# Kernel optimization log

Measured on AMD Instinct MI355X. Metric: run time of the kernel, lower is better.

## Reference

```python
"""Bidirectional hybrid encoder trunk: 4 interleaved layers with sandwich RMSNorm.

Layer i uses token mixer (i mod 2): even layers run a bidirectional Griffin
recurrent block (centred width-4 depthwise conv + forward and backward RG-LRU
scans with separate gate / decay parameters, summed, GeLU-gated), odd layers
run bidirectional grouped-query attention with per-head RMS-normalised q/k and
2-D axial rotary positions, swept in 128-query blocks. Every layer is followed
by a dense SwiGLU FFN. 16 learned meta tokens are prepended before layer 0 and
dropped at the end.

Inputs:  x (BATCH, SEQ, D_MODEL) float32 plus parameters (see setup_inputs).
Output:  (BATCH, SEQ, D_MODEL).
"""
import jax, jax.numpy as jnp
from jax import lax

D_MODEL = 1024
BATCH = 8
SEQ = 8192
DEPTH = 4

N_MIXERS = 2
N_LRU_LAYERS = (DEPTH + N_MIXERS - 1) // N_MIXERS
N_ATTN_LAYERS = DEPTH // N_MIXERS
N_META = 16
GRID_W = 64
RMS_EPS = 1e-6

D_RNN = D_MODEL
LRU_BLOCKS = 8
LRU_BLOCK_W = D_RNN // LRU_BLOCKS
CONV_W = 4
CONV_PAD_LEFT = 2
LRU_C = 8.0

HEAD_DIM = 128
N_HEADS = D_MODEL // HEAD_DIM
N_KV_HEADS = 2
GQA_GROUP = N_HEADS // N_KV_HEADS
ROPE_AXIS_DIM = HEAD_DIM // 2
ROPE_PAIRS = ROPE_AXIS_DIM // 2
ROPE_THETA = 10000.0
Q_BLOCK = 128
QKV_DIM = (N_HEADS + 2 * N_KV_HEADS) * HEAD_DIM

D_FF = -(-(8 * D_MODEL) // (3 * 256)) * 256


def _rmsnorm(x, g):
    xf = x.astype(jnp.float32)
    y = xf * lax.rsqrt(jnp.mean(xf * xf, axis=-1, keepdims=True) + RMS_EPS)
    return (y * g.astype(jnp.float32)).astype(x.dtype)


def _linear_scan(a, b):
    def combine(left, right):
        a_l, b_l = left
        a_r, b_r = right
        return a_l * a_r, a_r * b_l + b_r
    _, h = lax.associative_scan(combine, (a, b), axis=1)
    return h


def _rglru_direction(u, gate_w, gate_b, lam):
    B, L, _ = u.shape
    ub = u.reshape(B, L, LRU_BLOCKS, LRU_BLOCK_W)
    g = jnp.einsum('blnc,gncd->gblnd', ub, gate_w).reshape(2, B, L, D_RNN)
    g = jax.nn.sigmoid(g.astype(jnp.float32) + gate_b.astype(jnp.float32)[:, None, None, :])
    r, i = g[0], g[1]
    log_a = -LRU_C * r * jax.nn.softplus(-lam.astype(jnp.float32))
    a = jnp.exp(log_a)
    b = jnp.sqrt(-jnp.expm1(2.0 * log_a)) * (i * u.astype(jnp.float32))
    return _linear_scan(a, b)


def _rglru_mixer(h, w_in, conv_w, conv_b, gate_w, gate_b, lam, w_out):
    L = h.shape[1]
    proj = h @ w_in
    y_branch = jax.nn.gelu(proj[..., :D_RNN])
    x_branch = proj[..., D_RNN:]
    xp = jnp.pad(x_branch, ((0, 0), (CONV_PAD_LEFT, CONV_W - 1 - CONV_PAD_LEFT), (0, 0)))
    xc = conv_b
    for k in range(CONV_W):
        xc = xc + xp[:, k:k + L] * conv_w[k]
    fwd = _rglru_direction(xc, gate_w[0], gate_b[0], lam[0])
    bwd = jnp.flip(_rglru_direction(jnp.flip(xc, axis=1), gate_w[1], gate_b[1], lam[1]), axis=1)
    rec = (fwd + bwd).astype(h.dtype)
    return (rec * y_branch) @ w_out


def _axial_rope_angles(n_tokens):
    rows = n_tokens // GRID_W
    inv_freq = ROPE_THETA ** (-jnp.arange(0, ROPE_AXIS_DIM, 2, dtype=jnp.float32) / ROPE_AXIS_DIM)
    ang_r = jnp.arange(rows, dtype=jnp.float32)[:, None] * inv_freq
    ang_c = jnp.arange(GRID_W, dtype=jnp.float32)[:, None] * inv_freq
    ang = jnp.stack([jnp.broadcast_to(ang_r[:, None, :], (rows, GRID_W, ROPE_PAIRS)),
                     jnp.broadcast_to(ang_c[None, :, :], (rows, GRID_W, ROPE_PAIRS))], axis=2)
    ang = ang.reshape(rows * GRID_W, 2, ROPE_PAIRS)
    ang = jnp.concatenate([jnp.zeros((N_META, 2, ROPE_PAIRS), jnp.float32), ang], axis=0)
    return jnp.cos(ang), jnp.sin(ang)


def _apply_rope(x, cos, sin):
    xs = x.reshape(*x.shape[:-1], 2, 2, ROPE_PAIRS)
    x1, x2 = xs[..., 0, :], xs[..., 1, :]
    c = cos.astype(x.dtype)[None, :, None]
    s = sin.astype(x.dtype)[None, :, None]
    out = jnp.stack([x1 * c - x2 * s, x2 * c + x1 * s], axis=-2)
    return out.reshape(x.shape)


def _attn_block(qb, k, v):
    s = jnp.einsum('bqkgd,bskd->bkgqs', qb, k).astype(jnp.float32)
    p = jax.nn.softmax(s, axis=-1).astype(v.dtype)
    return jnp.einsum('bkgqs,bskd->bqkgd', p, v)


def _attention_mixer(h, w_qkv, q_gain, k_gain, w_out, cos, sin):
    B, L, _ = h.shape
    qkv = h @ w_qkv
    q = qkv[..., :N_HEADS * HEAD_DIM].reshape(B, L, N_HEADS, HEAD_DIM)
    k = qkv[..., N_HEADS * HEAD_DIM:(N_HEADS + N_KV_HEADS) * HEAD_DIM].reshape(B, L, N_KV_HEADS, HEAD_DIM)
    v = qkv[..., (N_HEADS + N_KV_HEADS) * HEAD_DIM:].reshape(B, L, N_KV_HEADS, HEAD_DIM)
    q = _apply_rope(_rmsnorm(q, q_gain), cos, sin) * (HEAD_DIM ** -0.5)
    k = _apply_rope(_rmsnorm(k, k_gain), cos, sin)
    q = q.reshape(B, L, N_KV_HEADS, GQA_GROUP, HEAD_DIM)
    out_meta = _attn_block(q[:, :N_META], k, v)
    n_blk = (L - N_META) // Q_BLOCK
    q_real = q[:, N_META:].reshape(B, n_blk, Q_BLOCK, N_KV_HEADS, GQA_GROUP, HEAD_DIM)
    q_real = q_real.transpose(1, 0, 2, 3, 4, 5)
    out_real = lax.map(lambda qb: _attn_block(qb, k, v), q_real)
    out_real = out_real.transpose(1, 0, 2, 3, 4, 5).reshape(B, L - N_META, N_KV_HEADS, GQA_GROUP, HEAD_DIM)
    o = jnp.concatenate([out_meta, out_real], axis=1).reshape(B, L, N_HEADS * HEAD_DIM)
    return o @ w_out


def _swiglu(h, w_in, w_out):
    gu = h @ w_in
    return (jax.nn.silu(gu[..., :D_FF]) * gu[..., D_FF:]) @ w_out


def setup_inputs(seed: int = 0) -> dict:
    key = jax.random.key(seed)
    ks = jax.random.split(key, 18)
    f32 = jnp.float32
    nrm = lambda k, shape, fan_in: jax.random.normal(k, shape, f32) * (fan_in ** -0.5)
    x = jax.random.normal(ks[0], (BATCH, SEQ, D_MODEL), f32)
    meta_tokens = jax.random.normal(ks[1], (N_META, D_MODEL), f32)
    norm_gains = 1.0 + 0.02 * jax.random.normal(ks[2], (DEPTH, 4, D_MODEL), f32)
    lru_w_in = nrm(ks[3], (N_LRU_LAYERS, D_MODEL, 2 * D_RNN), D_MODEL)
    lru_conv_w = nrm(ks[4], (N_LRU_LAYERS, CONV_W, D_RNN), CONV_W)
    lru_conv_b = 0.01 * jax.random.normal(ks[5], (N_LRU_LAYERS, D_RNN), f32)
    lru_gate_w = nrm(ks[6], (N_LRU_LAYERS, 2, 2, LRU_BLOCKS, LRU_BLOCK_W, LRU_BLOCK_W), LRU_BLOCK_W)
    lru_gate_b = 0.01 * jax.random.normal(ks[7], (N_LRU_LAYERS, 2, 2, D_RNN), f32)
    a_c = jax.random.uniform(ks[8], (N_LRU_LAYERS, 2, D_RNN), f32, 0.9, 0.999)
    s = a_c ** (1.0 / LRU_C)
    lru_lambda = jnp.log(s) - jnp.log1p(-s)
    lru_w_out = nrm(ks[9], (N_LRU_LAYERS, D_RNN, D_MODEL), D_RNN)
    attn_w_qkv = nrm(ks[10], (N_ATTN_LAYERS, D_MODEL, QKV_DIM), D_MODEL)
    attn_q_gain = 1.0 + 0.02 * jax.random.normal(ks[11], (N_ATTN_LAYERS, HEAD_DIM), f32)
    attn_k_gain = 1.0 + 0.02 * jax.random.normal(ks[12], (N_ATTN_LAYERS, HEAD_DIM), f32)
    attn_w_out = nrm(ks[13], (N_ATTN_LAYERS, N_HEADS * HEAD_DIM, D_MODEL), N_HEADS * HEAD_DIM)
    ffn_w_in = nrm(ks[14], (DEPTH, D_MODEL, 2 * D_FF), D_MODEL)
    ffn_w_out = nrm(ks[15], (DEPTH, D_FF, D_MODEL), D_FF)
    return {"x": x, "meta_tokens": meta_tokens, "norm_gains": norm_gains,
            "lru_w_in": lru_w_in, "lru_conv_w": lru_conv_w, "lru_conv_b": lru_conv_b,
            "lru_gate_w": lru_gate_w, "lru_gate_b": lru_gate_b, "lru_lambda": lru_lambda,
            "lru_w_out": lru_w_out, "attn_w_qkv": attn_w_qkv, "attn_q_gain": attn_q_gain,
            "attn_k_gain": attn_k_gain, "attn_w_out": attn_w_out,
            "ffn_w_in": ffn_w_in, "ffn_w_out": ffn_w_out}


def reference(x, meta_tokens, norm_gains, lru_w_in, lru_conv_w, lru_conv_b, lru_gate_w,
              lru_gate_b, lru_lambda, lru_w_out, attn_w_qkv, attn_q_gain, attn_k_gain,
              attn_w_out, ffn_w_in, ffn_w_out):
    B, S, _ = x.shape
    meta = jnp.broadcast_to(meta_tokens.astype(x.dtype)[None], (B, N_META, D_MODEL))
    h = jnp.concatenate([meta, x], axis=1)
    cos, sin = _axial_rope_angles(S)
    for layer in range(DEPTH):
        g = norm_gains[layer]
        slot = layer // N_MIXERS
        u = _rmsnorm(h, g[0])
        if layer % N_MIXERS == 0:
            m = _rglru_mixer(u, lru_w_in[slot], lru_conv_w[slot], lru_conv_b[slot],
                             lru_gate_w[slot], lru_gate_b[slot], lru_lambda[slot], lru_w_out[slot])
        else:
            m = _attention_mixer(u, attn_w_qkv[slot], attn_q_gain[slot], attn_k_gain[slot],
                                 attn_w_out[slot], cos, sin)
        h = h + _rmsnorm(m, g[1])
        u = _rmsnorm(h, g[2])
        h = h + _rmsnorm(_swiglu(u, ffn_w_in[layer], ffn_w_out[layer]), g[3])
    return h[:, N_META:]
```

## Files before the change

kernel.hip:

```cpp
#include <hip/hip_runtime.h>
#include <hip/hip_bf16.h>
#include <hip/hip_cooperative_groups.h>
#include <cstdio>
#include <cstdint>
#include <cmath>
namespace cg = cooperative_groups;

#define PG8_ROWS_VALID 65664
namespace pg8 {
#define PG8_LAS __attribute__((address_space(3)))
typedef unsigned short bf16_t;
typedef short bf16x8 __attribute__((ext_vector_type(8)));
typedef float f32x4 __attribute__((ext_vector_type(4)));
typedef unsigned u32x4 __attribute__((ext_vector_type(4)));
constexpr int BM = 256, BK = 64, HALF = 128, HTB = HALF * BK * 2  , STAGE_BYTES = 8 * HTB, NXCD = 8, WGM = 8;

__host__ __device__ __forceinline__ int lds_byte(int r, int c) { const int st = (r >> 4) * 2 + (c >> 5), rr = r & 15, cc = c & 31, ob = rr * 64 + cc * 2; return st * 1024 + (ob ^ (((ob >> 9) & 1) << 5)); }
__host__ __device__ __forceinline__ void stage_rc(int b, int& R, int& C) { const int st = b / 1024, sb = b % 1024, swz = sb ^ (((sb >> 9) & 1) << 5); R = (st >> 1) * 16 + swz / 64; C = (st & 1) * 32 + (swz % 64) / 2; }
__host__ __device__ __forceinline__ int perm32(int rho) { const int n = rho >> 4, i = rho & 15; return 8 * (i >> 2) + 4 * n + (i & 3); }

struct Unit { int pm, pn, k0, nt, part; };
struct Gemm { const bf16_t* A; const bf16_t* Bt; int M, N, K; };

struct StaticOrder {
// ... 210 lines not shown
  float ps = 0; for (int r = 0; r < 16; ++r) ps += p0[r]; for (int r = 0; r < 16; ++r) ps += p1[r];
  { auto rr = __builtin_amdgcn_permlane32_swap(__float_as_uint(ps), __float_as_uint(ps), false, false);
    ps = __uint_as_float(rr[0]) + __uint_as_float(rr[1]); }
  l_reg = l_reg * alpha + ps;
#define PK4(P, BASE, OUT) do { unsigned a0 = cvtpk(P[BASE + 0], P[BASE + 1]), a1 = cvtpk(P[BASE + 2], P[BASE + 3]);   \
    unsigned b0 = cvtpk(P[BASE + 4], P[BASE + 5]), b1 = cvtpk(P[BASE + 6], P[BASE + 7]);                              \
    auto r0 = __builtin_amdgcn_permlane32_swap(a0, b0, false, false); auto r1 = __builtin_amdgcn_permlane32_swap(a1, b1, false, false); \
    u32x4 w = {r0[0], r1[0], r0[1], r1[1]}; OUT = *reinterpret_cast<bf16x8*>(&w); } while (0)
  PK4(p0, 0, pa0); PK4(p0, 8, pa1); PK4(p1, 0, pa2); PK4(p1, 8, pa3);
#undef PK4
}
__device__ __forceinline__ void qkt(f32x16& p0, f32x16& p1, const bf16* Ks, const bf16x8* qr, int r32, int hi) {
  p0 = f32x16{}; p1 = f32x16{};
  for (int d0 = 0; d0 < 8; ++d0) { int cb = (d0 * 16 + hi * 8) * 2;
    bf16x8 b0 = *reinterpret_cast<const bf16x8*>((const char*)Ks + KSWZ(r32, cb));
    bf16x8 b1 = *reinterpret_cast<const bf16x8*>((const char*)Ks + KSWZ(32 + r32, cb));
    p0 = __builtin_amdgcn_mfma_f32_32x32x16_bf16(b0, qr[d0], p0, 0, 0, 0);
    p1 = __builtin_amdgcn_mfma_f32_32x32x16_bf16(b1, qr[d0], p1, 0, 0, 0); }
}
__device__ __forceinline__ int v_st(int k, int c) { const int kk = (k & ~0xC) | ((k & 4) << 1) | ((k & 8) >> 1); return ((kk >> 3) * 4 + (c >> 5)) * 512 + ((kk & 7) * 32 + (c & 31)) * 2; }
__device__ __forceinline__ int v_rd_base(int lane) { return ((lane & 3) << 3) | (((lane >> 2) & 3) << 6) | (((lane >> 4) & 1) << 5) | (((lane >> 5) & 1) << 8); }
constexpr int v_rd_off(int d0, int ks, int half) { return d0 * 512 + ks * 4096 + half * 2048; }
template <int OFF> __device__ __forceinline__ s16x4 tr_read(int vb) {
  s16x4 r; asm volatile("ds_read_b64_tr_b16 %0, %1 offset:%2" : "=&v"(r) : "v"(vb), "i"(OFF) : "memory"); return r;
}
template <int D0> __device__ __forceinline__ void pv_one(f32x16& od, int vb, bf16x8 pa0, bf16x8 pa1, bf16x8 pa2, bf16x8 pa3) {
  const s16x4 l0 = tr_read<v_rd_off(D0, 0, 0)>(vb), h0 = tr_read<v_rd_off(D0, 0, 1)>(vb), l1 = tr_read<v_rd_off(D0, 1, 0)>(vb), h1 = tr_read<v_rd_off(D0, 1, 1)>(vb);
  const s16x4 l2 = tr_read<v_rd_off(D0, 2, 0)>(vb), h2 = tr_read<v_rd_off(D0, 2, 1)>(vb), l3 = tr_read<v_rd_off(D0, 3, 0)>(vb), h3 = tr_read<v_rd_off(D0, 3, 1)>(vb);
  asm volatile("s_waitcnt lgkmcnt(0)" ::: "memory"); SBAR();
#define PK(L, H) (bf16x8){L[0], L[1], L[2], L[3], H[0], H[1], H[2], H[3]}
  od = __builtin_amdgcn_mfma_f32_32x32x16_bf16(pa0, PK(l0, h0), od, 0, 0, 0);
  od = __builtin_amdgcn_mfma_f32_32x32x16_bf16(pa1, PK(l1, h1), od, 0, 0, 0);
  od = __builtin_amdgcn_mfma_f32_32x32x16_bf16(pa2, PK(l2, h2), od, 0, 0, 0);
  od = __builtin_amdgcn_mfma_f32_32x32x16_bf16(pa3, PK(l3, h3), od, 0, 0, 0);
#undef PK
}
__device__ __forceinline__ void pv_d0(f32x16* o, int vb, bf16x8 pa0, bf16x8 pa1, bf16x8 pa2, bf16x8 pa3) {
  pv_one<0>(o[0], vb, pa0, pa1, pa2, pa3); pv_one<1>(o[1], vb, pa0, pa1, pa2, pa3); pv_one<2>(o[2], vb, pa0, pa1, pa2, pa3); pv_one<3>(o[3], vb, pa0, pa1, pa2, pa3);
}

struct AttSlot { bf16x8 vs0, vs1, ks0, ks1; };
struct AttCarry { bf16x8 qr[8]; AttSlot s[2]; };
__device__ __forceinline__ void att_preload(AttCarry& cy, const bf16* Qrow, const bf16* Kh, const bf16* Vh) {
  const int tid = threadIdx.x, sr = tid >> 4, sc = (tid & 15) * 8;
#pragma unroll
  for (int d0 = 0; d0 < 8; ++d0) cy.qr[d0] = ld8(Qrow + d0 * 16);
#pragma unroll
  for (int i = 0; i < 2; ++i) { const int k0 = i * KVBLK;
    cy.s[i].vs0 = ld8(&Vh[(long)(k0 + sr) * LDK + sc]); cy.s[i].vs1 = ld8(&Vh[(long)(k0 + 32 + sr) * LDK + sc]);
    cy.s[i].ks0 = ld8(&Kh[(long)(k0 + sr) * LDK + sc]); cy.s[i].ks1 = ld8(&Kh[(long)(k0 + 32 + sr) * LDK + sc]); }
}
template <bool PARTIAL, bool FIXED>
__device__ __forceinline__ void attn_unit(const bf16* __restrict__ Qrow, const bf16* __restrict__ Kh, const bf16* __restrict__ Vh,
                                          bf16* __restrict__ Ob, int NT, bool mask_last, float* __restrict__ PO, char* lds) {
  AttCarry cy;
  int tid_ = threadIdx.x; asm volatile("" : "+v"(tid_));
  const int tid = tid_, wid = tid >> 6, lane = tid & 63, r32 = lane & 31, hi = lane >> 5;
  bf16* V_lds = (bf16*)lds; bf16* K_lds = (bf16*)(lds + 3 * SHM_V);
  float* ws = (float*)(lds + 3 * SHM_V + 3 * SHM_K) + wid * 64; float* li_l = ws; float* al_l = ws + 32;
  float m_reg = FIXED ? 0.f : -1e30f, l_reg = 0; f32x16 o[4] = {}; bf16x8 (&qr)[8] = cy.qr;
  const bf16* Qw = Qrow;
  const int sr = tid >> 4, sc = (tid & 15) * 8, vst0 = v_st(sr, sc), vst1 = v_st(32 + sr, sc);
  const int vb0 = (int)(uintptr_t)V_lds + v_rd_base(lane);
  AttSlot (&sr_)[2] = cy.s;
#define SLOAD(i, k0) do { sr_[i].vs0 = ld8(&Vh[(long)((k0) + sr) * LDK + sc]); sr_[i].vs1 = ld8(&Vh[(long)((k0) + 32 + sr) * LDK + sc]); \
    sr_[i].ks0 = ld8(&Kh[(long)((k0) + sr) * LDK + sc]); sr_[i].ks1 = ld8(&Kh[(long)((k0) + 32 + sr) * LDK + sc]); } while (0)
#define SLOADP(i, Kp, Vp, k0) do { sr_[i].vs0 = ld8(&(Vp)[(long)((k0) + sr) * LDK + sc]); sr_[i].vs1 = ld8(&(Vp)[(long)((k0) + 32 + sr) * LDK + sc]); \
    sr_[i].ks0 = ld8(&(Kp)[(long)((k0) + sr) * LDK + sc]); sr_[i].ks1 = ld8(&(Kp)[(long)((k0) + 32 + sr) * LDK + sc]); } while (0)
#define SWRITE(b, i) do { *(bf16x8*)((char*)V_lds + (b) * SHM_V + vst0) = sr_[i].vs0;          \
    *(bf16x8*)((char*)V_lds + (b) * SHM_V + vst1) = sr_[i].vs1; int kc = sc * 2;               \
    *(bf16x8*)((char*)K_lds + (b) * SHM_K + KSWZ(sr, kc)) = sr_[i].ks0;                       \
    *(bf16x8*)((char*)K_lds + (b) * SHM_K + KSWZ(32 + sr, kc)) = sr_[i].ks1; } while (0)
#define SWAIT() asm volatile("s_waitcnt vmcnt(4)" ::: "memory")
#define RESC(a) do { if (__any((a) < 1.f)) { if (hi == 0) al_l[r32] = (a); asm volatile("s_waitcnt lgkmcnt(0)" ::: "memory"); \
    for (int d = 0; d < 4; ++d) for (int r = 0; r < 16; ++r) o[d][r] *= al_l[crow(r, hi)]; } } while (0)
  f32x16 pA0, pA1, pB0, pB1; float mnA, mnB, alA, alB; bf16x8 pa0, pa1, pa2, pa3;
  int bp = 0, bc = 1, bn = 2;
#pragma unroll
  for (int d0 = 0; d0 < 8; ++d0) qr[d0] = ld8(Qw + d0 * 16);
  SLOAD(0, 0); SLOAD(1, KVBLK);
  SWRITE(0, 0); __syncthreads();
  qkt(pA0, pA1, K_lds, qr, r32, hi);
  SLOAD(0, 2 * KVBLK); SBAR();
  if constexpr (FIXED) { partialSM_fixed(pA0); alA = 1.f; } else partialSM(pA0, pA1, m_reg, mnA, alA);
  SWAIT(); SWRITE(1, 1);
#define ROT3() do { const int t_ = bp; bp = bc; bc = bn; bn = t_; } while (0)
  int j = 1;
  for (; j + 2 < NT; j += 2) {
    __syncthreads();
    SBAR(); qkt(pB0, pB1, (bf16*)((char*)K_lds + bc * SHM_K), qr, r32, hi);
    finishSM(pA0, pA1, alA, l_reg, pa0, pa1, pa2, pa3); SBAR();
    SLOAD(1, (j + 2) * KVBLK); SBAR();
    pv_d0(o, vb0 + bp * (int)SHM_V, pa0, pa1, pa2, pa3);
    if constexpr (FIXED) { partialSM_fixed(pB0); alB = 1.f; } else { partialSM(pB0, pB1, m_reg, mnB, alB); RESC(alB); }
    SWAIT(); SWRITE(bn, 0);
    ROT3();
    __syncthreads();
    SBAR(); qkt(pA0, pA1, (bf16*)((char*)K_lds + bc * SHM_K), qr, r32, hi);
    finishSM(pB0, pB1, alB, l_reg, pa0, pa1, pa2, pa3); SBAR();
    SLOAD(0, (j + 3) * KVBLK); SBAR();
    pv_d0(o, vb0 + bp * (int)SHM_V, pa0, pa1, pa2, pa3);
    if constexpr (FIXED) { partialSM_fixed(pA0); alA = 1.f; } else { partialSM(pA0, pA1, m_reg, mnA, alA); RESC(alA); }
    SWAIT(); SWRITE(bn, 1);
    ROT3();
  }
  {
    __syncthreads();
    SBAR(); qkt(pB0, pB1, (bf16*)((char*)K_lds + bc * SHM_K), qr, r32, hi);
    finishSM(pA0, pA1, alA, l_reg, pa0, pa1, pa2, pa3); SBAR();
    pv_d0(o, vb0 + bp * (int)SHM_V, pa0, pa1, pa2, pa3);
    if constexpr (FIXED) { partialSM_fixed(pB0); alB = 1.f; } else { partialSM(pB0, pB1, m_reg, mnB, alB); RESC(alB); }
    SWRITE(bn, 0);
    ROT3();
    __syncthreads();
    SBAR(); qkt(pA0, pA1, (bf16*)((char*)K_lds + bc * SHM_K), qr, r32, hi);
    if (mask_last) {
      asm volatile("; masked tail tile" ::: "memory");
      const float NEG = -INFINITY;
#pragma unroll
      for (int r = 8; r < 16; ++r) pA0[r] = NEG;
#pragma unroll
      for (int r = 0; r < 16; ++r) pA1[r] = NEG;
    }
    finishSM(pB0, pB1, alB, l_reg, pa0, pa1, pa2, pa3); SBAR();
    pv_d0(o, vb0 + bp * (int)SHM_V, pa0, pa1, pa2, pa3);
    if constexpr (FIXED) { partialSM_fixed(pA0); alA = 1.f; } else { partialSM(pA0, pA1, m_reg, mnA, alA); RESC(alA); }
    ROT3();
  }
#undef ROT3
  SBAR(); finishSM(pA0, pA1, alA, l_reg, pa0, pa1, pa2, pa3); SBAR();
  pv_d0(o, vb0 + bp * (int)SHM_V, pa0, pa1, pa2, pa3);
  if (PARTIAL) {
    if (wid < 2) { float* po = PO + (wid * QBLK) * 128;
#pragma unroll
      for (int r = 0; r < 16; ++r) { const int orow = crow(r, hi);
#pragma unroll
        for (int d0 = 0; d0 < 4; ++d0) po[orow * 128 + d0 * 32 + r32] = o[d0][r]; }
      if (hi == 0) { PO[8192 + (wid * QBLK + r32) * 2] = m_reg; PO[8192 + (wid * QBLK + r32) * 2 + 1] = l_reg; } }
    __syncthreads();
    return;
  }
  if (hi == 0) li_l[r32] = l_reg; asm volatile("s_waitcnt lgkmcnt(0)" ::: "memory");
  float rli[16];
#pragma unroll
  for (int r = 0; r < 16; ++r) rli[r] = __builtin_amdgcn_rcpf(li_l[crow(r, hi)]);
  __syncthreads();
  unsigned short* stg = (unsigned short*)(lds + wid * 8192);
#pragma unroll
  for (int r = 0; r < 16; ++r) { const int orow = crow(r, hi);
#pragma unroll
    for (int d0 = 0; d0 < 4; ++d0) { const float v = o[d0][r] * rli[r]; stg[orow * 128 + d0 * 32 + r32] = (unsigned short)(cvtpk(v, v) & 0xffffu); } }
  asm volatile("s_waitcnt lgkmcnt(0)" ::: "memory");
#pragma unroll
  for (int it = 0; it < 8; ++it) { const int row = it * 4 + (lane >> 4), c16 = lane & 15;
    const bf16x8 v = *reinterpret_cast<const bf16x8*>((const char*)stg + row * 256 + c16 * 16);
    *reinterpret_cast<bf16x8*>(Ob + (long)(wid * QBLK + row) * LDO + c16 * 8) = v; }
  __syncthreads();
#undef SLOAD
#undef SLOADP
#undef SWRITE
#undef SWAIT
#undef RESC
}
#undef KSWZ
#undef SBAR
}

#define LAS __attribute__((address_space(3)))
typedef unsigned short bf16raw;
typedef short bf16x8 __attribute__((ext_vector_type(8)));
typedef float f32x4 __attribute__((ext_vector_type(4)));
typedef float f32x2 __attribute__((ext_vector_type(2)));
typedef unsigned u32x4 __attribute__((ext_vector_type(4)));
typedef unsigned u32x2 __attribute__((ext_vector_type(2)));

constexpr int DM = 1024, NB = 8, SEQ = 8192, NMETA = 16, LTOK = SEQ + NMETA, MTOK = NB * LTOK, MPAD = 65792;
constexpr int DFF = 2816, QKVD = 1536, NTHREADS = 512;
constexpr float RMS_EPS = 1e-6f;
constexpr int LDS_BYTES = 147456;
static_assert(MPAD % 256 == 0 && MPAD >= MTOK + 128, "row padding");
constexpr size_t WS_H = 0;
constexpr size_t WS_U = WS_H + (size_t)MPAD * DM * 4;
constexpr size_t WS_BIG = WS_U + (size_t)MPAD * DM * 2;
constexpr size_t WS_MB = WS_BIG + (size_t)MPAD * DFF * 2;
constexpr size_t WS_W = WS_MB + (size_t)MPAD * DM * 2;
constexpr size_t WO_LRU_IN = 0, WO_LRU_OUT = WO_LRU_IN + 2ul * 2048 * 1024, WO_GATE = WO_LRU_OUT + 2ul * 1024 * 1024, WO_QKV = WO_GATE + 64ul * 128 * 128,
                 WO_AO = WO_QKV + 2ul * 1536 * 1024, WO_F1 = WO_AO + 2ul * 1024 * 1024, WO_F2 = WO_F1 + 4ul * 5632 * 1024, WO_END = WO_F2 + 4ul * 1024 * 2816;
constexpr int LT = 48, NCHUNK = LTOK / LT;
static_assert(NCHUNK * LT == LTOK, "chunking");
constexpr size_t WS_SUM = WS_W + WO_END * 2;
constexpr size_t WS_CARRY = WS_SUM + (size_t)NB * NCHUNK * 2 * 1024 * 8;
constexpr size_t WS_ROPE = WS_CARRY + (size_t)NB * NCHUNK * 2 * 1024 * 4;
constexpr size_t WS_CTL = WS_ROPE + 128 * 32 * 8;
constexpr size_t WS_TAILP = WS_CTL + 16384;
constexpr size_t WS_END = WS_TAILP + 4ul * 128 * 1024 * 4;
constexpr int MREG = 65536, TAIL_S = 4;
constexpr int LDS_MISC = 147200;

__device__ __forceinline__ unsigned cvt_pk(float lo, float hi) { unsigned r; asm volatile("v_cvt_pk_bf16_f32 %0, %1, %2" : "=v"(r) : "v"(lo), "v"(hi)); return r; }
__device__ __forceinline__ float bf_lo(unsigned w) { return __uint_as_float(w << 16); }
__device__ __forceinline__ float bf_hi(unsigned w) { return __uint_as_float(w & 0xffff0000u); }
__device__ __forceinline__ float wave_sum(float v) {
#pragma unroll
    for (int o = 1; o < 64; o <<= 1) v += __shfl_xor(v, o);
    return v;
}
__device__ __forceinline__ float sigmoidf_fast(float x) { return __builtin_amdgcn_rcpf(1.0f + __builtin_amdgcn_exp2f(-1.4426950408889634f * x)); }
__device__ __forceinline__ float gelu_tanh(float x) {
    const float z = x * (1.0f + 0.044715f * x * x) * (2.0f * 0.7978845608028654f);
// ... 361 lines not shown
        LDS_BAR();
        f32x4 acc[3][2][2];
#pragma unroll
        for (int mt = 0; mt < 3; ++mt)
#pragma unroll
            for (int g = 0; g < 2; ++g)
#pragma unroll
                for (int nt = 0; nt < 2; ++nt) acc[mt][g][nt] = (f32x4){0.f, 0.f, 0.f, 0.f};
#pragma unroll
        for (int ks = 0; ks < 4; ++ks) {
#pragma unroll
            for (int mt = 0; mt < 3; ++mt) { const bf16x8 af = *(const LAS bf16x8*)(XCB + (mt * 16 + fr) * 272 + (ks * 32 + fq * 8) * 2);
#pragma unroll
                for (int g = 0; g < 2; ++g)
#pragma unroll
                    for (int nt = 0; nt < 2; ++nt) acc[mt][g][nt] = __builtin_amdgcn_mfma_f32_16x16x32_bf16(af, w.f[g][nt][ks], acc[mt][g][nt], 0, 0, 0); } }
#pragma unroll
        for (int nt = 0; nt < 2; ++nt) { const int ch = cq * 32 + nt * 16 + fr;
            const float nbr = -1.4426950408889634f * cc.br[nt], nbi = -1.4426950408889634f * cc.bi[nt], k8 = cc.k8[nt];
#pragma unroll
            for (int mt = 0; mt < 3; ++mt)
#pragma unroll
                for (int ip = 0; ip < 4; ip += 2) { const int tk = mt * 16 + fq * 4 + ip;
                    const f32x2 xr2 = (f32x2){acc[mt][0][nt][ip], acc[mt][0][nt][ip + 1]}, xi2 = (f32x2){acc[mt][1][nt][ip], acc[mt][1][nt][ip + 1]};
                    const f32x2 tr = xr2 * (-1.4426950408889634f) + nbr, ti = xi2 * (-1.4426950408889634f) + nbi;
                    f32x2 er, ei; er.x = __builtin_amdgcn_exp2f(tr.x); er.y = __builtin_amdgcn_exp2f(tr.y); ei.x = __builtin_amdgcn_exp2f(ti.x); ei.y = __builtin_amdgcn_exp2f(ti.y);
                    er = er + 1.0f; ei = ei + 1.0f;
                    f32x2 r, ig; r.x = __builtin_amdgcn_rcpf(er.x); r.y = __builtin_amdgcn_rcpf(er.y); ig.x = __builtin_amdgcn_rcpf(ei.x); ig.y = __builtin_amdgcn_rcpf(ei.y);
                    const f32x2 la = r * k8;
                    f32x2 a; a.x = __builtin_amdgcn_exp2f(la.x); a.y = __builtin_amdgcn_exp2f(la.y);
                    const f32x2 y = 1.0f - a * a;
                    f32x2 sq; sq.x = __builtin_amdgcn_sqrtf(y.x); sq.y = __builtin_amdgcn_sqrtf(y.y);
                    const f32x2 xc2 = (f32x2){XCF[tk * 128 + ch], XCF[(tk + 1) * 128 + ch]};
                    const f32x2 bb = sq * ig * xc2;
                    acc[mt][0][nt][ip] = a.x; acc[mt][0][nt][ip + 1] = a.y; acc[mt][1][nt][ip] = bb.x; acc[mt][1][nt][ip + 1] = bb.y; } }
        if (dir) lru_scan<FINAL, true>(acc, HF, SUMS, sbase, hin0, hin1, cq, fr, fq, lane);
        else     lru_scan<FINAL, false>(acc, HF, SUMS, sbase, hin0, hin1, cq, fr, fq, lane);
        if (FINAL) {
            const u32x4 yv0 = (pr < 24) ? *(const u32x4*)(Y + (row0 + 2 * pr) * DM + n * 128 + cgp * 8) : (u32x4){0u, 0u, 0u, 0u};
            const u32x4 yv1 = (pr < 24) ? *(const u32x4*)(Y + (row0 + 2 * pr + 1) * DM + n * 128 + cgp * 8) : (u32x4){0u, 0u, 0u, 0u};
            LDS_BAR();
            if (pr < 24) {
#pragma unroll
                for (int j = 0; j < 2; ++j) { const int t = 2 * pr + j; const u32x4 yv = j ? yv1 : yv0;
                    const LAS float* hf = HF + t * AB_RS + cgp * 8; const LAS float* hb = HF + AB_PL + t * AB_RS + cgp * 8;
                    const f32x4 f0 = *(const LAS f32x4*)hf, f1 = *(const LAS f32x4*)(hf + 4), b0 = *(const LAS f32x4*)hb, b1 = *(const LAS f32x4*)(hb + 4);
                    const f32x4 z0 = (f0 + b0) * (f32x4){bf_lo(yv.x), bf_hi(yv.x), bf_lo(yv.y), bf_hi(yv.y)}, z1 = (f1 + b1) * (f32x4){bf_lo(yv.z), bf_hi(yv.z), bf_lo(yv.w), bf_hi(yv.w)};
                    u32x4 o; o.x = cvt_pk(z0[0], z0[1]); o.y = cvt_pk(z0[2], z0[3]); o.z = cvt_pk(z1[0], z1[1]); o.w = cvt_pk(z1[2], z1[3]);
                    *(u32x4*)(Y + (row0 + t) * DM + n * 128 + cgp * 8) = o; } }
        }
        LDS_BAR();
    }
}
__device__ __forceinline__ void lru_carry(const f32x2* SUMS, float* CARRY, int G, int bid, int wid, int lane) {
    if (wid != 0) return;
    for (int gt = bid * 64 + lane; gt < NB * 2 * DM; gt += G * 64) { const int b = gt >> 11, sd = (gt >> 10) & 1, gch = gt & 1023;
        float h = 0.f;
        if (sd == 0) {
#pragma unroll 19
            for (int c = 0; c < NCHUNK; ++c) { const size_t i = ((size_t)(b * NCHUNK + c) * 2 + sd) * DM + gch; CARRY[i] = h; const f32x2 s = SUMS[i]; h = s.x * h + s.y; } }
        else {
#pragma unroll 19
            for (int c = NCHUNK - 1; c >= 0; --c) { const size_t i = ((size_t)(b * NCHUNK + c) * 2 + sd) * DM + gch; CARRY[i] = h; const f32x2 s = SUMS[i]; h = s.x * h + s.y; } }
    }
}

typedef unsigned v4u __attribute__((ext_vector_type(4)));
#define XB_TMO      128
#define XB_XCNT(j)  (256  + 64 * (j))
#define XB_XSUB(j)  (1280 + 64 * (j))
#define XB_XGEN(j)  (2304 + 64 * (j))
#define XB_TOP      3328
#define XB_TOPGEN   3392
#define XCD_BAR_WORDS 3456
#define XB_SPIN_CAP (1u << 18)

__device__ __forceinline__ unsigned xb_ld(unsigned* p)              { return __hip_atomic_load(p, __ATOMIC_RELAXED, __HIP_MEMORY_SCOPE_AGENT); }
__device__ __forceinline__ unsigned xb_add(unsigned* p, unsigned v) { return __hip_atomic_fetch_add(p, v, __ATOMIC_RELAXED, __HIP_MEMORY_SCOPE_AGENT); }
__device__ __forceinline__ unsigned xb_xcc_id() { return (unsigned)__builtin_amdgcn_s_getreg((3 << 11) | 20) & 0xFu; }
#define XB_SPIN(cond, bar) do { unsigned _sp = 0; while (cond) { __builtin_amdgcn_s_sleep(1); \
    if ((++_sp & 255u) == 0u) { if (xb_ld(&(bar)[XB_TMO])) break; if (_sp > XB_SPIN_CAP) { atomicAdd(&(bar)[XB_TMO], 1u); break; } } } } while (0)

struct XcdBarrier {
    unsigned* bar; unsigned x;
    volatile LAS unsigned* st;
};

__device__ __forceinline__ XcdBarrier xcd_barrier_post(unsigned* bar, volatile LAS unsigned* st) {
    XcdBarrier b; b.bar = bar; b.x = xb_xcc_id(); b.st = st;
    if (threadIdx.x == 0) (void)xb_add(&bar[XB_XCNT(b.x)], 1u);
    return b;
}
__device__ __forceinline__ void xcd_barrier_complete(unsigned* bar, unsigned x, unsigned& nloc, unsigned& nx) {
    const unsigned G = gridDim.x * gridDim.y * gridDim.z;
    unsigned sum, cnt, mine, sp = 0u;
    for (;;) {
        sum = 0u; cnt = 0u; mine = 0u;
#pragma unroll
        for (unsigned j = 0; j < 16; ++j) { const unsigned c = xb_ld(&bar[XB_XCNT(j)]); sum += c; cnt += (c > 0u) ? 1u : 0u; mine = (j == x) ? c : mine; }
        if (sum == G) break;
        __builtin_amdgcn_s_sleep(1);
        if ((++sp & 255u) == 0u) { if (xb_ld(&bar[XB_TMO])) break; if (sp > XB_SPIN_CAP) { atomicAdd(&bar[XB_TMO], 1u); break; } }
    }
    nloc = mine > 0u ? mine : 1u; nx = cnt > 0u ? cnt : 1u;
}

__device__ __forceinline__ void xcd_barrier(const XcdBarrier& b) {
    asm volatile("s_waitcnt vmcnt(0)" ::: "memory");
    __syncthreads();
    if (threadIdx.x == 0) {
        unsigned* bar = b.bar;
        __builtin_amdgcn_s_waitcnt(0);
        unsigned nloc = b.st[0], nx = b.st[1];
        if (nloc == 0u) { xcd_barrier_complete(bar, b.x, nloc, nx); b.st[0] = nloc; b.st[1] = nx; }
        const unsigned old = xb_add(&bar[XB_XSUB(b.x)], 1u);
        const unsigned gen = old / nloc;
// ... 25 lines not shown
#else
#define GEMM_RUN(EPI, Aptr, Bptr, Nn, Kk, Eobj) GEMM_RUN_S(EPI, Aptr, Bptr, Nn, Kk, Eobj, true, 1)
#define GEMM_RUN_T(EPI, Aptr, Bptr, Nn, Kk, Eobj, TAIL) GEMM_RUN_S(EPI, Aptr, Bptr, Nn, Kk, Eobj, TAIL, 1)
#define GEMM_RUN_S(EPI, Aptr, Bptr, Nn, Kk, Eobj, TAIL, SPL) do { pg8::Gemm g_{(const pg8::bf16_t*)(Aptr), (const pg8::bf16_t*)(Bptr), MPAD, (Nn), (Kk)}; int bid_ = blockIdx.x; asm volatile("" : "+s"(bid_)); int G_ = gridDim.x; asm volatile("" : "+s"(G_)); pg8::StaticOrder S_; S_.init(MPAD, (Nn), (Kk), G_, bid_, (TAIL), (SPL)); \
    pg8::gemm_phase<EPI, pg8::StaticOrder, EPI::ALIGN, true>((PG8_LAS unsigned char*)lds, g_, S_, (Eobj)); } while (0)
#endif

__global__ void __launch_bounds__(NTHREADS, 2) mega_fwd(Args args) {
    extern __shared__ __attribute__((aligned(16))) unsigned char lds[];
    cg::grid_group grid = cg::this_grid();
#define FRESH() int tid = threadIdx.x; asm volatile("" : "+v"(tid)); int bid = blockIdx.x; asm volatile("" : "+s"(bid)); int G = gridDim.x; asm volatile("" : "+s"(G)); const int NGW = G * 8; \
    const int lane = tid & 63, wid = __builtin_amdgcn_readfirstlane(tid >> 6), gw = bid * 8 + wid; (void)lane; (void)gw; (void)NGW
    unsigned char* ws = args.ws;
    const float* x = args.in[0]; const float* meta = args.in[1]; const float* gains = args.in[2];
    bf16raw* OB0 = (bf16raw*)(ws + WS_H); float* RS0 = (float*)(ws + WS_H + (size_t)MPAD * DM * 2); bf16raw* U0 = (bf16raw*)(ws + WS_U);
    bf16raw* BIG0 = (bf16raw*)(ws + WS_BIG); bf16raw* MB0 = (bf16raw*)(ws + WS_MB);
    bf16raw* Wb0 = (bf16raw*)(ws + WS_W); f32x2* SUMS = (f32x2*)(ws + WS_SUM); float* CARRY = (float*)(ws + WS_CARRY); f32x2* ROPE = (f32x2*)(ws + WS_ROPE);

    {
        FRESH();
        LAS float* scr = (LAS float*)((LAS unsigned char*)lds + wid * 16384);
        bf16raw* OB = OB0; float* RS = RS0; bf16raw* U = U0; bf16raw* Wb = Wb0;
        convert_group(args.in[3], 1024, 2048, 2, Wb + WO_LRU_IN, 0, gains, 8 * DM, scr, gw, NGW, lane);
        convert_group(args.in[9], 1024, 1024, 2, Wb + WO_LRU_OUT, 0, nullptr, 0, scr, gw, NGW, lane);
        convert_group(args.in[6], 128, 128, 64, Wb + WO_GATE, 0, nullptr, 0, scr, gw, NGW, lane);
        convert_group(args.in[10], 1024, 1536, 2, Wb + WO_QKV, 2, gains + 4 * DM, 8 * DM, scr, gw, NGW, lane);
        convert_group(args.in[13], 1024, 1024, 2, Wb + WO_AO, 0, nullptr, 0, scr, gw, NGW, lane);
        convert_group(args.in[14], 1024, 5632, 4, Wb + WO_F1, 1, gains + 2 * DM, 4 * DM, scr, gw, NGW, lane);
        convert_group(args.in[15], 2816, 1024, 4, Wb + WO_F2, 0, nullptr, 0, scr, gw, NGW, lane);
        for (int i = bid * NTHREADS + tid; i < 128 * 32; i += G * NTHREADS) { const int pos = i >> 5, p = i & 31;
            const float inv_freq = (float)exp(-(double)p * (9.210340371976184 / 32.0));
            const float ang = (float)pos * inv_freq;
            double rev = (double)ang * 0.15915494309189535; rev -= floor(rev);
            ROPE[i] = (f32x2){__builtin_amdgcn_cosf((float)rev), __builtin_amdgcn_sinf((float)rev)}; }
        resid_pass(0, x, meta, nullptr, U, RS, OB, nullptr, nullptr, gw, NGW, lane);
        if (bid == 0) for (int i = tid; i < 4096; i += NTHREADS) ((unsigned*)(ws + WS_CTL))[i] = 0u;
        if (tid < 2) ((volatile LAS unsigned*)((LAS unsigned char*)lds + LDS_MISC))[tid] = 0u;
    }
    grid.sync();
    const XcdBarrier xbar = xcd_barrier_post((unsigned*)(ws + WS_CTL), (volatile LAS unsigned*)((LAS unsigned char*)lds + LDS_MISC));
#define GSYNC() xcd_barrier(xbar)

    for (int layer = 0; layer < 4; ++layer) {
        const int slot = layer >> 1; const float* gl = gains + (size_t)layer * 4 * DM;
        size_t zl = 0; asm volatile("" : "+s"(zl));
        float* TAILP = (float*)(ws + WS_TAILP) + zl;
        bf16raw* OB = OB0 + zl; float* RS = RS0 + zl; bf16raw* U = U0 + zl; bf16raw* BIG = BIG0 + zl; bf16raw* MB = MB0 + zl; bf16raw* Wb = Wb0 + zl; bf16raw* Yb = BIG; bf16raw* Xb = BIG + (size_t)MPAD * DM;
        if ((layer & 1) == 0) {
            { EpiLruIn E{Yb, Xb, RS}; GEMM_RUN(EpiLruIn, U, Wb + WO_LRU_IN + (size_t)slot * 2048 * 1024, 2048, 1024, E); }
            GSYNC();
#ifndef NO_LRU
            { FRESH(); lru_pass<false>((LAS unsigned char*)lds, slot, Wb + WO_GATE, Xb, Yb, args.in[4], args.in[5], args.in[7], args.in[8], SUMS, CARRY, G, bid, tid, wid, lane); }
            GSYNC();
            { FRESH(); lru_carry(SUMS, CARRY, G, bid, wid, lane); }
            GSYNC();
            { FRESH(); lru_pass<true>((LAS unsigned char*)lds, slot, Wb + WO_GATE, Xb, Yb, args.in[4], args.in[5], args.in[7], args.in[8], SUMS, CARRY, G, bid, tid, wid, lane); }
#endif
            GSYNC();
        } else {
            { EpiQkv E{BIG, RS, args.in[11] + slot * 128, args.in[12] + slot * 128, ROPE, (LAS float*)((LAS unsigned char*)lds + 131072)}; GEMM_RUN(EpiQkv, U, Wb + WO_QKV + (size_t)slot * 1536 * 1024, 1536, 1024, E); }
            GSYNC();
#ifndef NO_ATT
            { int bid = blockIdx.x; asm volatile("" : "+s"(bid)); int G = gridDim.x; asm volatile("" : "+s"(G));
              int tq = threadIdx.x; asm volatile("" : "+v"(tq));
#define ATT_IDS() int tq_ = threadIdx.x; asm volatile("" : "+v"(tq_)); const int qw = tq_ >> 6, qr32 = tq_ & 31, qhi = (tq_ >> 5) & 1
              bool fixed_ok;
              { const float* qg_ = args.in[11] + slot * 128; const float* kg_ = args.in[12] + slot * 128; const int l_ = tq & 63;
                float bq = fmaxf(fabsf(qg_[l_]), fabsf(qg_[l_ + 64])), bk = fmaxf(fabsf(kg_[l_]), fabsf(kg_[l_ + 64]));
#pragma unroll
                for (int o_ = 1; o_ < 64; o_ <<= 1) { bq = fmaxf(bq, __shfl_xor(bq, o_)); bk = fmaxf(bk, __shfl_xor(bk, o_)); }
                const float bound = 0.088388347648318440f * 1.4426950408889634f * 128.0f * bq * bk * 1.02f;
                fixed_ok = __builtin_amdgcn_readfirstlane((int)(bound <= 60.0f)) != 0; }
              float* PART = (float*)(ws + WS_SUM) + zl;
              if (layer < 3)   for (int it = bid; it < 16 * 43; it += G) { const int bk = it / 43, s = it - bk * 43, b = bk >> 1, kvh = bk & 1; const size_t rb = (size_t)b * LTOK;
                  ATT_IDS(); const int Rm = (qw * 32 + qr32) & 63, g4 = Rm >> 4, jm = Rm & 15;
                  if (fixed_ok) att::attn_unit<true, true>((const att::bf16*)(BIG + (rb + jm) * QKVD + (kvh * 4 + g4) * 128 + qhi * 8), (const att::bf16*)(BIG + (rb + 192 * s) * QKVD + 1024 + kvh * 128),
                                       (const att::bf16*)(BIG + (rb + 192 * s) * QKVD + 1280 + kvh * 128), nullptr, 3, s == 42, PART + (size_t)it * 8320, (char*)lds);
                  else att::attn_unit<true, false>((const att::bf16*)(BIG + (rb + jm) * QKVD + (kvh * 4 + g4) * 128 + qhi * 8), (const att::bf16*)(BIG + (rb + 192 * s) * QKVD + 1024 + kvh * 128),
                                       (const att::bf16*)(BIG + (rb + 192 * s) * QKVD + 1280 + kvh * 128), nullptr, 3, s == 42, PART + (size_t)it * 8320, (char*)lds); }
              for (int u = bid; u < NB * 8 * 32; u += G) { const int h = u & 7, kvh = h >> 2, qb = (u >> 3) & 31, b = u >> 8;
                  ATT_IDS(); const size_t rb = (size_t)b * LTOK, q0 = rb + NMETA + 256 * qb;
                  if (fixed_ok) att::attn_unit<false, true>((const att::bf16*)(BIG + (q0 + qw * 32 + qr32) * QKVD + h * 128 + qhi * 8), (const att::bf16*)(BIG + rb * QKVD + 1024 + kvh * 128),
                                        (const att::bf16*)(BIG + rb * QKVD + 1280 + kvh * 128), (att::bf16*)(OB + q0 * DM + h * 128), 129, true, nullptr, (char*)lds);
                  else att::attn_unit<false, false>((const att::bf16*)(BIG + (q0 + qw * 32 + qr32) * QKVD + h * 128 + qhi * 8), (const att::bf16*)(BIG + rb * QKVD + 1024 + kvh * 128),
                                        (const att::bf16*)(BIG + rb * QKVD + 1280 + kvh * 128), (att::bf16*)(OB + q0 * DM + h * 128), 129, true, nullptr, (char*)lds); } }
            if (layer < 3) { GSYNC();
            { FRESH(); const float* PART = (const float*)(ws + WS_SUM) + zl; constexpr float C = 1.0f;
              for (int gt = bid * NTHREADS + tid; gt < 16 * 64 * 128; gt += G * NTHREADS) { const int bk = gt >> 13, R = (gt >> 7) & 63, d = gt & 127, b = bk >> 1, kvh = bk & 1;
                  const float* pb = PART + (size_t)bk * 43 * 8320;
                  float M = -3.0e38f;
                  for (int s = 0; s < 43; ++s) M = fmaxf(M, pb[(size_t)s * 8320 + 8192 + R * 2]);
                  float L = 0.f, O = 0.f;
                  for (int s = 0; s < 43; ++s) { const float w = __builtin_amdgcn_exp2f((pb[(size_t)s * 8320 + 8192 + R * 2] - M) * C);
                      L += w * pb[(size_t)s * 8320 + 8192 + R * 2 + 1]; O += w * pb[(size_t)s * 8320 + R * 128 + d]; }
                  const float v = O / L;
                  OB[((size_t)b * LTOK + (R & 15)) * DM + (kvh * 4 + (R >> 4)) * 128 + d] = (bf16raw)(cvt_pk(v, v) & 0xffffu); } } }
#endif
            GSYNC();
        }
        { const bf16raw* Ap = (layer & 1) ? OB : Yb; const bf16raw* Bp = (layer & 1) ? Wb + WO_AO + (size_t)slot * 1024 * 1024 : Wb + WO_LRU_OUT + (size_t)slot * 1024 * 1024;
          EpiPlain E{MB, DM, nullptr, TAILP}; GEMM_RUN_S(EpiPlain, Ap, Bp, 1024, 1024, E, true, TAIL_S); }
        GSYNC();
        { FRESH(); resid_pass(1, nullptr, nullptr, MB, U, RS, nullptr, gl + DM, nullptr, gw, NGW, lane, TAILP); }
        GSYNC();
        { EpiSwiglu E{BIG, RS}; GEMM_RUN_T(EpiSwiglu, U, Wb + WO_F1 + (size_t)layer * 5632 * 1024, 5632, 1024, E, true); }
        GSYNC();
        { EpiPlain E{MB, DM, nullptr, TAILP}; GEMM_RUN_S(EpiPlain, BIG, Wb + WO_F2 + (size_t)layer * 1024 * 2816, 1024, 2816, E, true, TAIL_S); }
        GSYNC();
        if (layer < 3) { { FRESH(); resid_pass(1, nullptr, nullptr, MB, U, RS, nullptr, gl + 3 * DM, nullptr, gw, NGW, lane, TAILP); } GSYNC(); }
        else { FRESH(); resid_pass(2, nullptr, nullptr, MB, U, RS, nullptr, gl + 3 * DM, args.out, gw, NGW, lane, TAILP); }
    }
}

extern "C" void kernel_launch(void* const* d_in, const int* in_sizes, int n_in, void* d_out, int out_size, void* d_ws, size_t ws_size, hipStream_t stream) {
    static int grid = 0;
    if (grid == 0) {
        if (n_in != 16 || ws_size < WS_END) { fprintf(stderr, "kernel_launch: n_in %d ws %zu (need %zu)\n", n_in, ws_size, (size_t)WS_END); grid = -1; return; }
        int dev = 0, cus = 0, per_cu = 0;
        hipGetDevice(&dev); hipDeviceGetAttribute(&cus, hipDeviceAttributeMultiprocessorCount, dev);
        if (hipFuncSetAttribute((const void*)mega_fwd, hipFuncAttributeMaxDynamicSharedMemorySize, LDS_BYTES) != hipSuccess) { fprintf(stderr, "kernel_launch: hipFuncSetAttribute failed\n"); grid = -1; return; }
        if (hipOccupancyMaxActiveBlocksPerMultiprocessor(&per_cu, (const void*)mega_fwd, NTHREADS, LDS_BYTES) != hipSuccess || per_cu < 1) { fprintf(stderr, "kernel_launch: occupancy query gave %d\n", per_cu); per_cu = 1; }
        (void)hipGetLastError();
        grid = cus * per_cu;
    }
    if (grid < 0) return;
    Args a{};
    for (int i = 0; i < 16; ++i) a.in[i] = (const float*)d_in[i];
    a.out = (float*)d_out; a.ws = (unsigned char*)d_ws;
    void* kargs[] = {&a};
    hipError_t e = hipLaunchCooperativeKernel((const void*)mega_fwd, dim3(grid), dim3(NTHREADS), kargs, LDS_BYTES, stream);
    if (e != hipSuccess) fprintf(stderr, "kernel_launch: cooperative launch failed: %s (grid %d)\n", hipGetErrorString(e), grid);
}
```

Baseline: 12.23 ms.

## Parallelize LRU chunk-carry scan across waves and prefetch next attention unit

The LRU carry propagation previously ran on one wave per block with a serial loop over all chunks. It now splits the chunks among all waves: each wave composes its segment, publishes the (P,Q) summary to LDS, and rescans with the incoming carry. Separately, the attention unit issues dummy loads of the next unit's Q/K/V head rows near the end of the current unit so they are warmed into cache. The new path adds block-level syncs and extra register pressure (22-element array), and the prefetch loads touch only a small slice of each row.

After: 12.15 ms (median of 2 runs). No clear change (-0.6%).

```diff
diff --git a/kernel.hip b/kernel.hip
--- a/kernel.hip
+++ b/kernel.hip
@@ -286,8 +286,9 @@
 }
 template <bool PARTIAL, bool FIXED>
 __device__ __forceinline__ void attn_unit(const bf16* __restrict__ Qrow, const bf16* __restrict__ Kh, const bf16* __restrict__ Vh,
-                                          bf16* __restrict__ Ob, int NT, bool mask_last, float* __restrict__ PO, char* lds) {
-  AttCarry cy;
+                                          bf16* __restrict__ Ob, int NT, bool mask_last, float* __restrict__ PO, char* lds,
+                                          const bf16* Qb_n = nullptr, const bf16* Kh_n = nullptr, const bf16* Vh_n = nullptr) {
+  AttCarry cy; unsigned warm0 = 0u, warm1 = 0u;
   int tid_ = threadIdx.x; asm volatile("" : "+v"(tid_));
   const int tid = tid_, wid = tid >> 6, lane = tid & 63, r32 = lane & 31, hi = lane >> 5;
   bf16* V_lds = (bf16*)lds; bf16* K_lds = (bf16*)(lds + 3 * SHM_V);
@@ -342,6 +343,10 @@
     __syncthreads();
     SBAR(); qkt(pB0, pB1, (bf16*)((char*)K_lds + bc * SHM_K), qr, r32, hi);
     finishSM(pA0, pA1, alA, l_reg, pa0, pa1, pa2, pa3); SBAR();
+    if constexpr (!PARTIAL) { const int i1 = tid & 255;
+      warm0 = *(const unsigned*)(Qb_n + (long)(tid >> 1) * LDQ + (tid & 1) * 64);
+      warm1 = *(const unsigned*)((tid < 256 ? Kh_n : Vh_n) + (long)(i1 >> 1) * LDK + (i1 & 1) * 64); }
+    SBAR();
     pv_d0(o, vb0 + bp * (int)SHM_V, pa0, pa1, pa2, pa3);
     if constexpr (FIXED) { partialSM_fixed(pB0); alB = 1.f; } else { partialSM(pB0, pB1, m_reg, mnB, alB); RESC(alB); }
     SWRITE(bn, 0);
@@ -389,6 +394,7 @@
   for (int it = 0; it < 8; ++it) { const int row = it * 4 + (lane >> 4), c16 = lane & 15;
     const bf16x8 v = *reinterpret_cast<const bf16x8*>((const char*)stg + row * 256 + c16 * 16);
     *reinterpret_cast<bf16x8*>(Ob + (long)(wid * QBLK + row) * LDO + c16 * 8) = v; }
+  asm volatile("" :: "v"(warm0 ^ warm1));
   __syncthreads();
 #undef SLOAD
 #undef SLOADP
@@ -856,16 +862,25 @@
         LDS_BAR();
     }
 }
-__device__ __forceinline__ void lru_carry(const f32x2* SUMS, float* CARRY, int G, int bid, int wid, int lane) {
-    if (wid != 0) return;
-    for (int gt = bid * 64 + lane; gt < NB * 2 * DM; gt += G * 64) { const int b = gt >> 11, sd = (gt >> 10) & 1, gch = gt & 1023;
+__device__ __forceinline__ void lru_carry(LAS unsigned char* lds, const f32x2* SUMS, float* CARRY, int G, int bid, int wid, int lane) {
+    LAS f32x2* XS = (LAS f32x2*)lds;
+    for (int cb = bid; cb < NB * 2 * (DM / 64); cb += G) { const int bd = cb >> 4, b = bd >> 1, sd = bd & 1, gch = (cb & 15) * 64 + lane;
+        const int q0 = wid * 21 + (wid < 3 ? wid : 3), qn = 21 + (wid < 3 ? 1 : 0);
+        f32x2 ab[22]; float P = 1.f, Q = 0.f;
+#pragma unroll
+        for (int i = 0; i < 22; ++i) { const int q = q0 + i, c = sd ? (NCHUNK - 1 - q) : q;
+            ab[i] = (i < qn) ? SUMS[((size_t)(b * NCHUNK + c) * 2 + sd) * DM + gch] : (f32x2){1.f, 0.f}; }
+#pragma unroll
+        for (int i = 0; i < 22; ++i) { Q = ab[i].x * Q + ab[i].y; P *= ab[i].x; }
+        XS[wid * 64 + lane] = (f32x2){P, Q};
+        __syncthreads();
         float h = 0.f;
-        if (sd == 0) {
-#pragma unroll 19
-            for (int c = 0; c < NCHUNK; ++c) { const size_t i = ((size_t)(b * NCHUNK + c) * 2 + sd) * DM + gch; CARRY[i] = h; const f32x2 s = SUMS[i]; h = s.x * h + s.y; } }
-        else {
-#pragma unroll 19
-            for (int c = NCHUNK - 1; c >= 0; --c) { const size_t i = ((size_t)(b * NCHUNK + c) * 2 + sd) * DM + gch; CARRY[i] = h; const f32x2 s = SUMS[i]; h = s.x * h + s.y; } }
+        for (int s2 = 0; s2 < wid; ++s2) { const f32x2 t = XS[s2 * 64 + lane]; h = t.x * h + t.y; }
+#pragma unroll
+        for (int i = 0; i < 22; ++i) { const int q = q0 + i, c = sd ? (NCHUNK - 1 - q) : q;
+            if (i < qn) CARRY[((size_t)(b * NCHUNK + c) * 2 + sd) * DM + gch] = h;
+            h = ab[i].x * h + ab[i].y; }
+        __syncthreads();
     }
 }
 
@@ -997,7 +1012,7 @@
 #ifndef NO_LRU
             { FRESH(); lru_pass<false>((LAS unsigned char*)lds, slot, Wb + WO_GATE, Xb, Yb, args.in[4], args.in[5], args.in[7], args.in[8], SUMS, CARRY, G, bid, tid, wid, lane); }
             GSYNC();
-            { FRESH(); lru_carry(SUMS, CARRY, G, bid, wid, lane); }
+            { FRESH(); lru_carry((LAS unsigned char*)lds, SUMS, CARRY, G, bid, wid, lane); }
             GSYNC();
             { FRESH(); lru_pass<true>((LAS unsigned char*)lds, slot, Wb + WO_GATE, Xb, Yb, args.in[4], args.in[5], args.in[7], args.in[8], SUMS, CARRY, G, bid, tid, wid, lane); }
 #endif
@@ -1025,10 +1040,13 @@
                                        (const att::bf16*)(BIG + (rb + 192 * s) * QKVD + 1280 + kvh * 128), nullptr, 3, s == 42, PART + (size_t)it * 8320, (char*)lds); }
               for (int u = bid; u < NB * 8 * 32; u += G) { const int h = u & 7, kvh = h >> 2, qb = (u >> 3) & 31, b = u >> 8;
                   ATT_IDS(); const size_t rb = (size_t)b * LTOK, q0 = rb + NMETA + 256 * qb;
+                  const int u2 = (u + G < NB * 8 * 32) ? u + G : u, h2 = u2 & 7, kvh2 = h2 >> 2; const size_t rb2 = (size_t)(u2 >> 8) * LTOK, q02 = rb2 + NMETA + 256 * ((u2 >> 3) & 31);
                   if (fixed_ok) att::attn_unit<false, true>((const att::bf16*)(BIG + (q0 + qw * 32 + qr32) * QKVD + h * 128 + qhi * 8), (const att::bf16*)(BIG + rb * QKVD + 1024 + kvh * 128),
-                                        (const att::bf16*)(BIG + rb * QKVD + 1280 + kvh * 128), (att::bf16*)(OB + q0 * DM + h * 128), 129, true, nullptr, (char*)lds);
+                                        (const att::bf16*)(BIG + rb * QKVD + 1280 + kvh * 128), (att::bf16*)(OB + q0 * DM + h * 128), 129, true, nullptr, (char*)lds,
+                                        (const att::bf16*)(BIG + q02 * QKVD + h2 * 128), (const att::bf16*)(BIG + rb2 * QKVD + 1024 + kvh2 * 128), (const att::bf16*)(BIG + rb2 * QKVD + 1280 + kvh2 * 128));
                   else att::attn_unit<false, false>((const att::bf16*)(BIG + (q0 + qw * 32 + qr32) * QKVD + h * 128 + qhi * 8), (const att::bf16*)(BIG + rb * QKVD + 1024 + kvh * 128),
-                                        (const att::bf16*)(BIG + rb * QKVD + 1280 + kvh * 128), (att::bf16*)(OB + q0 * DM + h * 128), 129, true, nullptr, (char*)lds); } }
+                                        (const att::bf16*)(BIG + rb * QKVD + 1280 + kvh * 128), (att::bf16*)(OB + q0 * DM + h * 128), 129, true, nullptr, (char*)lds,
+                                        (const att::bf16*)(BIG + q02 * QKVD + h2 * 128), (const att::bf16*)(BIG + rb2 * QKVD + 1024 + kvh2 * 128), (const att::bf16*)(BIG + rb2 * QKVD + 1280 + kvh2 * 128)); } }
             if (layer < 3) { GSYNC();
             { FRESH(); const float* PART = (const float*)(ws + WS_SUM) + zl; constexpr float C = 1.0f;
               for (int gt = bid * NTHREADS + tid; gt < 16 * 64 * 128; gt += G * NTHREADS) { const int bk = gt >> 13, R = (gt >> 7) & 63, d = gt & 127, b = bk >> 1, kvh = bk & 1;
```
